# Kernel optimization log

Measured on AMD Instinct MI355X. Metric: run time of the kernel, lower is better.

## Reference

```python
import jax, jax.numpy as jnp
from jax import lax

D_MODEL = 1024
BATCH = 8
SEQ = 2048
DEPTH = 4
DEC_BATCH = 128
DEC_SEQ = 1
PAST_LEN = 8192

HEAD_DIM = 64
N_HEADS = 8
N_KV = 2
GQA_G = N_HEADS // N_KV
WINDOW = 128
BLK = WINDOW
ROPE_THETA = 10000.0
R_HEADS = 4
R_DK = 128
R_DV = 128
HGRN_CHUNK = 64
ATTN_W = N_HEADS * HEAD_DIM
KV_W = N_KV * HEAD_DIM
R_KW = R_HEADS * R_DK
R_VW = R_HEADS * R_DV
MIX_W = ATTN_W + R_VW
P_IN = ATTN_W + 2 * KV_W + 2 * R_KW + 2 * R_VW
N_MEM = 256
X_HEADS = 4
X_HEAD_DIM = D_MODEL // X_HEADS
D_FF = 2816
CONV_W = 3
EPS = 1e-6


def rms_norm(x, g):
    x32 = x.astype(jnp.float32)
    y = x32 * lax.rsqrt(jnp.mean(x32 * x32, axis=-1, keepdims=True) + EPS)
    return (y * g.astype(jnp.float32)).astype(x.dtype)


def rope(x, pos):
    half = HEAD_DIM // 2
    inv_freq = ROPE_THETA ** (-jnp.arange(half, dtype=jnp.float32) / half)
    ang = pos.astype(jnp.float32)[:, None] * inv_freq[None, :]
    cos = jnp.cos(ang)[None, :, None, :]
    sin = jnp.sin(ang)[None, :, None, :]
    x32 = x.astype(jnp.float32)
    x1, x2 = x32[..., :half], x32[..., half:]
    return jnp.concatenate([x1 * cos - x2 * sin, x2 * cos + x1 * sin], axis=-1).astype(x.dtype)


def sink_attention(q, k, v, mask, sink):
    s = jnp.einsum('...qkgd,...skd->...kgqs', q.astype(jnp.float32), k.astype(jnp.float32)) * (HEAD_DIM ** -0.5)
    s = jnp.where(mask, s, -jnp.inf)
    sk = sink.astype(jnp.float32)[..., None, None]
    m = jnp.maximum(jnp.max(s, axis=-1, keepdims=True), sk)
    p = jnp.exp(s - m)
    p = p / (jnp.sum(p, axis=-1, keepdims=True) + jnp.exp(sk - m))
    return jnp.einsum('...kgqs,...skd->...qkgd', p, v.astype(jnp.float32))


def swa_prompt(q, k, v, sink):
    B, L = q.shape[0], q.shape[1]
    nb = L // BLK
    qb = q.reshape(B, nb, BLK, N_KV, GQA_G, HEAD_DIM)
    pad = ((0, 0), (BLK, 0), (0, 0), (0, 0))
    kp = jnp.pad(k, pad).reshape(B, nb + 1, BLK, N_KV, HEAD_DIM)
    vp = jnp.pad(v, pad).reshape(B, nb + 1, BLK, N_KV, HEAD_DIM)
    kb = jnp.concatenate([kp[:, :-1], kp[:, 1:]], axis=2)
    vb = jnp.concatenate([vp[:, :-1], vp[:, 1:]], axis=2)
    qpos = jnp.arange(nb)[:, None] * BLK + jnp.arange(BLK)[None, :]
    kpos = jnp.arange(nb)[:, None] * BLK - BLK + jnp.arange(2 * BLK)[None, :]
    diff = qpos[:, :, None] - kpos[:, None, :]
    mask = (diff >= 0) & (diff <= WINDOW) & (kpos[:, None, :] >= 0)
    mask = mask[None, :, None, None]
    o = sink_attention(qb, kb, vb, mask, sink.reshape(N_KV, GQA_G))
    return o.reshape(B, L, ATTN_W)


def swa_sample(q, k, v, buf_k, buf_v, pos, sink):
    DB, L = q.shape[0], q.shape[1]
    W = buf_k.shape[1]
    kk = jnp.concatenate([buf_k.astype(k.dtype), k], axis=1)
    vv = jnp.concatenate([buf_v.astype(v.dtype), v], axis=1)
    kpos = jnp.concatenate([pos[0] - W + jnp.arange(W, dtype=jnp.int32), pos])
    diff = pos[:, None] - kpos[None, :]
    mask = (diff >= 0) & (diff <= WINDOW)
    o = sink_attention(q.reshape(DB, L, N_KV, GQA_G, HEAD_DIM), kk, vv, mask, sink.reshape(N_KV, GQA_G))
    return o.reshape(DB, L, ATTN_W)


def hgrn_chunked(q, g, k, v, s0, chunk):
    B, L = q.shape[0], q.shape[1]
    n = L // chunk

    def to_chunks(t):
        return jnp.moveaxis(t.reshape(B, n, chunk, t.shape[2], t.shape[3]), 1, 0)

    tril = jnp.tril(jnp.ones((chunk, chunk), dtype=bool))[None, :, :, None, None]

    def step(S, inp):
        qc, gc, kc, vc = inp
        b = jnp.cumsum(gc, axis=1)
        dec = jnp.exp(jnp.where(tril, b[:, :, None] - b[:, None, :], -jnp.inf))
        att = jnp.einsum('btshk,bshk->bhts', qc[:, :, None] * dec, kc)
        o = jnp.einsum('bhts,bshv->bthv', att, vc) + jnp.einsum('bthk,bhkv->bthv', qc * jnp.exp(b), S)
        b_last = b[:, -1]
        S = jnp.exp(b_last)[..., None] * S + jnp.einsum('bshk,bshv->bhkv', kc * jnp.exp(b_last[:, None] - b), vc)
        return S, o

    S, o = lax.scan(step, s0, (to_chunks(q), to_chunks(g), to_chunks(k), to_chunks(v)))
    o = jnp.moveaxis(o, 0, 1).reshape(B, L, R_HEADS, R_DV)
    return o, S


def hgrn_branch(qr, fr, ir, gr, lb_l, gn_l, s0, chunk):
    B, L = qr.shape[0], qr.shape[1]
    lb = lb_l.reshape(R_HEADS, R_DK)
    z = fr.astype(jnp.float32).reshape(B, L, R_HEADS, R_DK)
    logf = jnp.logaddexp(jnp.log(lb), jnp.log1p(-lb) + jax.nn.log_sigmoid(z))
    k = (1.0 - lb) * jax.nn.sigmoid(-z)
    q = jax.nn.silu(qr.astype(jnp.float32)).reshape(B, L, R_HEADS, R_DK)
    v = ir.astype(jnp.float32).reshape(B, L, R_HEADS, R_DV)
    o, S = hgrn_chunked(q, logf, k, v, s0, chunk)
    o = o * lax.rsqrt(jnp.mean(o * o, axis=-1, keepdims=True) + EPS) * gn_l.astype(jnp.float32).reshape(R_HEADS, R_DV)
    o = o.reshape(B, L, R_VW) * jax.nn.silu(gr.astype(jnp.float32))
    return o, S


def token_mixer(h, pos, w_in_l, w_o_l, sink_l, lb_l, gn_l, s0, chunk, buf_k, buf_v):
    B, L = h.shape[0], h.shape[1]
    proj = h @ w_in_l
    offs = [ATTN_W, ATTN_W + KV_W, ATTN_W + 2 * KV_W, ATTN_W + 2 * KV_W + R_KW,
            ATTN_W + 2 * KV_W + 2 * R_KW, ATTN_W + 2 * KV_W + 2 * R_KW + R_VW]
    qa, ka, va, qr, fr, ir, gr = jnp.split(proj, offs, axis=-1)
    qa = rope(qa.reshape(B, L, N_HEADS, HEAD_DIM), pos)
    ka = rope(ka.reshape(B, L, N_KV, HEAD_DIM), pos)
    va = va.reshape(B, L, N_KV, HEAD_DIM)
    if buf_k is None:
        attn = swa_prompt(qa, ka, va, sink_l)
    else:
        attn = swa_sample(qa, ka, va, buf_k, buf_v, pos, sink_l)
    rec, S = hgrn_branch(qr, fr, ir, gr, lb_l, gn_l, s0, chunk)
    mixed = jnp.concatenate([attn, rec], axis=-1).astype(h.dtype) @ w_o_l
    return mixed, ka, va, S


def cross_attention(h, mk, mv, w_xq_l, w_xo_l):
    B, L = h.shape[0], h.shape[1]
    q = (h @ w_xq_l).reshape(B, L, X_HEADS, X_HEAD_DIM)
    s = jnp.einsum('bqhd,bmhd->bhqm', q.astype(jnp.float32), mk.astype(jnp.float32)) * (X_HEAD_DIM ** -0.5)
    p = jax.nn.softmax(s, axis=-1)
    o = jnp.einsum('bhqm,bmhd->bqhd', p, mv.astype(jnp.float32))
    return o.reshape(B, L, D_MODEL).astype(h.dtype) @ w_xo_l


def conv_ffn(h, w_up_l, conv_w_l, conv_b_l, w_down_l, buf):
    u = h @ w_up_l
    L = u.shape[1]
    up = jnp.concatenate([buf.astype(u.dtype), u], axis=1)
    c = conv_b_l
    for j in range(CONV_W):
        c = c + up[:, j:j + L] * conv_w_l[j]
    a, b = jnp.split(c, 2, axis=-1)
    y = (jax.nn.silu(a) * b) @ w_down_l
    return y, up[:, -(CONV_W - 1):]


def setup_inputs(seed: int = 0) -> dict:
    key = jax.random.key(seed)
    ks = jax.random.split(key, 32)
    nrm = jax.random.normal
    f32 = jnp.float32
    w_buf = min(WINDOW, PAST_LEN)

    def gain(k, shape):
        return 1.0 + 0.05 * nrm(k, shape, f32)

    return {
        'x_prompt': nrm(ks[0], (BATCH, SEQ, D_MODEL), f32),
        'x_sample': nrm(ks[1], (DEC_BATCH, DEC_SEQ, D_MODEL), f32),
        'cache_win_k': nrm(ks[2], (DEPTH, DEC_BATCH, w_buf, N_KV, HEAD_DIM), f32),
        'cache_win_v': nrm(ks[3], (DEPTH, DEC_BATCH, w_buf, N_KV, HEAD_DIM), f32),
        'cache_mem_k': nrm(ks[4], (DEPTH, DEC_BATCH, N_MEM, X_HEADS, X_HEAD_DIM), f32),
        'cache_mem_v': nrm(ks[5], (DEPTH, DEC_BATCH, N_MEM, X_HEADS, X_HEAD_DIM), f32),
        'state_hgrn': 0.3 * nrm(ks[6], (DEPTH, DEC_BATCH, R_HEADS, R_DK, R_DV), f32),
        'cache_ffn_conv': nrm(ks[7], (DEPTH, DEC_BATCH, CONV_W - 1, 2 * D_FF), f32),
        'mem_prompt': nrm(ks[8], (BATCH, N_MEM, D_MODEL), f32),
        'w_in': nrm(ks[9], (DEPTH, D_MODEL, P_IN), f32) * D_MODEL ** -0.5,
        'w_o': nrm(ks[10], (DEPTH, MIX_W, D_MODEL), f32) * MIX_W ** -0.5,
        'attn_sinks': 0.5 * nrm(ks[11], (DEPTH, N_HEADS), f32),
        'lb_logits': 0.5 * nrm(ks[12], (DEPTH, R_KW), f32),
        'hgrn_norm': gain(ks[13], (DEPTH, R_VW)),
        'w_xq': nrm(ks[14], (DEPTH, D_MODEL, D_MODEL), f32) * D_MODEL ** -0.5,
        'w_xk': nrm(ks[15], (DEPTH, D_MODEL, D_MODEL), f32) * D_MODEL ** -0.5,
        'w_xv': nrm(ks[16], (DEPTH, D_MODEL, D_MODEL), f32) * D_MODEL ** -0.5,
        'w_xo': nrm(ks[17], (DEPTH, D_MODEL, D_MODEL), f32) * D_MODEL ** -0.5,
        'w_up': nrm(ks[18], (DEPTH, D_MODEL, 2 * D_FF), f32) * D_MODEL ** -0.5,
        'conv_w': nrm(ks[19], (DEPTH, CONV_W, 2 * D_FF), f32) * CONV_W ** -0.5,
        'conv_b': 0.02 * nrm(ks[20], (DEPTH, 2 * D_FF), f32),
        'w_down': nrm(ks[21], (DEPTH, D_FF, D_MODEL), f32) * D_FF ** -0.5,
        'g_pre_mix': gain(ks[22], (DEPTH, D_MODEL)),
        'g_post_mix': gain(ks[23], (DEPTH, D_MODEL)),
        'g_pre_x': gain(ks[24], (DEPTH, D_MODEL)),
        'g_post_x': gain(ks[25], (DEPTH, D_MODEL)),
        'g_mem': gain(ks[26], (DEPTH, D_MODEL)),
        'g_pre_ffn': gain(ks[27], (DEPTH, D_MODEL)),
        'g_post_ffn': gain(ks[28], (DEPTH, D_MODEL)),
    }


def reference(x_prompt, x_sample, cache_win_k, cache_win_v, cache_mem_k, cache_mem_v, state_hgrn, cache_ffn_conv,
              mem_prompt, w_in, w_o, attn_sinks, lb_logits, hgrn_norm, w_xq, w_xk, w_xv, w_xo, w_up, conv_w, conv_b,
              w_down, g_pre_mix, g_post_mix, g_pre_x, g_post_x, g_mem, g_pre_ffn, g_post_ffn):
    c = jnp.cumsum(jax.nn.softmax(lb_logits.astype(jnp.float32), axis=0), axis=0)
    lb = c - c[0:1]

    xp, xs = x_prompt, x_sample
    Bp, Lp = xp.shape[0], xp.shape[1]
    Ls = xs.shape[1]
    pos_p = jnp.arange(Lp, dtype=jnp.int32)
    pos_s = PAST_LEN + jnp.arange(Ls, dtype=jnp.int32)
    n_keep = min(WINDOW, Lp)
    chunk_p = min(HGRN_CHUNK, Lp)

    wkp, wvp, wks, wvs, mkp, mvp, hsp, hss, cvp, cvs = [], [], [], [], [], [], [], [], [], []
    for l in range(DEPTH):
        mp, kp_, vp_, Sp = token_mixer(rms_norm(xp, g_pre_mix[l]), pos_p, w_in[l], w_o[l], attn_sinks[l], lb[l],
                                       hgrn_norm[l], jnp.zeros((Bp, R_HEADS, R_DK, R_DV), jnp.float32), chunk_p,
                                       None, None)
        xp = xp + rms_norm(mp, g_post_mix[l])
        ms, ks_, vs_, Ss = token_mixer(rms_norm(xs, g_pre_mix[l]), pos_s, w_in[l], w_o[l], attn_sinks[l], lb[l],
                                       hgrn_norm[l], state_hgrn[l].astype(jnp.float32), Ls,
                                       cache_win_k[l], cache_win_v[l])
        xs = xs + rms_norm(ms, g_post_mix[l])
        wkp.append(kp_[:, -n_keep:])
        wvp.append(vp_[:, -n_keep:])
        wks.append(ks_)
# ... rest of the reference not shown
```

## Files before the change

### kernel.hip

```cpp
#include <hip/hip_runtime.h>
#include <cstdio>
#include <cstdint>
#include <cmath>
namespace pg8 {
#define PG8_LAS __attribute__((address_space(3)))
typedef unsigned short bf16_t;
typedef short bf16x8 __attribute__((ext_vector_type(8)));
typedef float f32x4 __attribute__((ext_vector_type(4)));
typedef unsigned u32x4 __attribute__((ext_vector_type(4)));
constexpr int BM = 256, BK = 64, HALF = 128, HTB = HALF * BK * 2  , STAGE_BYTES = 8 * HTB, NXCD = 8, WGM = 8;

__host__ __device__ __forceinline__ int lds_byte(int r, int c) { const int st = (r >> 4) * 2 + (c >> 5), rr = r & 15, cc = c & 31, ob = rr * 64 + cc * 2; return st * 1024 + (ob ^ (((ob >> 9) & 1) << 5)); }
__host__ __device__ __forceinline__ void stage_rc(int b, int& R, int& C) { const int st = b / 1024, sb = b % 1024, swz = sb ^ (((sb >> 9) & 1) << 5); R = (st >> 1) * 16 + swz / 64; C = (st & 1) * 32 + (swz % 64) / 2; }
__host__ __device__ __forceinline__ int perm32(int rho) { const int n = rho >> 4, i = rho & 15; return 8 * (i >> 2) + 4 * n + (i & 3); }

struct Unit { int pm, pn; };
struct Gemm { const bf16_t* A; const bf16_t* Bt; int M, N, K; };

struct StaticOrder {
    int nM, nN, nwg, G, c;
    __host__ __device__ void init(int M, int N, int G_, int c_) { nM = M / BM; nN = N / BM; nwg = nM * nN; G = G_; c = c_; }
    __host__ __device__ bool next(int i, Unit& u) const {
        const long L = (long)i * G + c; if (L >= nwg) return false;
        int wgid = (int)L; { const int q = nwg / NXCD, r = nwg % NXCD, xcd = wgid % NXCD, off = wgid / NXCD; wgid = (xcd < r ? xcd * (q + 1) : r * (q + 1) + (xcd - r) * q) + off; }
// ... 77 lines not shown
            PG8_WAIT_V(8); PG8_WAIT_L(0); PG8_BAR; PG8_MMA(0, 0, At, B0); PG8_MMA(0, 1, At, B1); PG8_BAR; PG8_SCHED;
            PG8_LDA(At, 1, 1); PG8_STAGE(PG8_SB(1, 0), b3, voffB); PG8_STAGE(PG8_SB(1, 1), b3 + hstep, voffB); PG8_STAGE(PG8_SA(1, 0), a3, voffA);
            PG8_WAIT_V(8); PG8_WAIT_L(0); PG8_BAR; PG8_MMA(1, 0, At, B0); PG8_MMA(1, 1, At, B1); PG8_BAR; PG8_SCHED;
            } else {
            PG8_LDB(B0, 0, 0); PG8_SCHED; PG8_LDA(At, 0, 0); PG8_STAGE(PG8_SA(1, 1), a1 + hstep, voffA);
            PG8_WAIT_L(8); PG8_BAR; PG8_WAIT_L(0); PG8_MMA(0, 0, At, B0); PG8_BAR; PG8_SCHED;
            PG8_LDB(B1, 0, 1); PG8_STAGE(PG8_SB(0, 0), b2, voffB);
            PG8_BAR; PG8_WAIT_L(0); PG8_MMA(0, 1, At, B1); PG8_BAR;
            PG8_LDA(At, 0, 1); PG8_STAGE(PG8_SA(0, 0), a2, voffA);
            PG8_BAR; PG8_WAIT_L(0); PG8_MMA(1, 0, At, B0); PG8_BAR; PG8_SCHED;
            PG8_STAGE(PG8_SB(0, 1), b2 + hstep, voffB);
            PG8_WAIT_V(6); PG8_BAR; PG8_MMA(1, 1, At, B1); PG8_BAR;
            PG8_LDB(B0, 1, 0); PG8_SCHED; PG8_LDA(At, 1, 0); PG8_STAGE(PG8_SA(0, 1), a2 + hstep, voffA);
            PG8_WAIT_L(8); PG8_BAR; PG8_WAIT_L(0); PG8_MMA(0, 0, At, B0); PG8_BAR; PG8_SCHED;
            PG8_LDB(B1, 1, 1); PG8_STAGE(PG8_SB(1, 0), b3, voffB);
            PG8_BAR; PG8_WAIT_L(0); PG8_MMA(0, 1, At, B1); PG8_BAR;
            PG8_LDA(At, 1, 1); PG8_STAGE(PG8_SA(1, 0), a3, voffA);
            PG8_BAR; PG8_WAIT_L(0); PG8_MMA(1, 0, At, B0); PG8_BAR; PG8_SCHED;
            PG8_STAGE(PG8_SB(1, 1), b3 + hstep, voffB);
            PG8_WAIT_V(6); PG8_BAR; PG8_MMA(1, 1, At, B1); PG8_BAR;
            }
        }
        if constexpr (ALIGN_EPI) { if (wr == 0) PG8_BAR; }
        if constexpr (!Epi::AFTER_DRAIN) { E(acc, cur, wr, wc, fr, fq); S.done(cur); }
        if (!has_next) break;
#pragma unroll
        for (int a = 0; a < 2; ++a)
#pragma unroll
            for (int b = 0; b < 2; ++b)
#pragma unroll
                for (int m = 0; m < 4; ++m)
#pragma unroll
                    for (int n = 0; n < 2; ++n) acc[a][b][m][n] = (f32x4){0.f, 0.f, 0.f, 0.f};
        cur = nxt; cA = nA; cB = nB; ++ui;
        if constexpr (ALIGN_EPI) { if (wr == 1) PG8_BAR; }
    }
    PG8_WAIT_V(0);
    if constexpr (!ALIGN_EPI) { if (wr == 0) PG8_BAR; }
    PG8_BAR;
    if constexpr (Epi::AFTER_DRAIN) { E.fused(acc, cur, wr, wc, fr, fq, lds, wid, lane); S.done(cur); }
#undef PG8_SA
#undef PG8_SB
#undef PG8_STAGE
#undef PG8_LDA
#undef PG8_LDB
#undef PG8_MMA
// ... 90 lines not shown
__device__ __forceinline__ unsigned pk2(float lo, float hi) { return f2bf(lo) | (f2bf(hi) << 16); }
__device__ __forceinline__ float bf2f(unsigned short b) { return __builtin_bit_cast(float, (unsigned)b << 16); }
__device__ __forceinline__ float bflo(unsigned w) { return __builtin_bit_cast(float, w << 16); }
__device__ __forceinline__ float bfhi(unsigned w) { return __builtin_bit_cast(float, w & 0xffff0000u); }
__device__ __forceinline__ float sigmoidf_(float z) { return 1.0f / (1.0f + __expf(-z)); }
__device__ __forceinline__ float siluf_(float z) { return z * __builtin_amdgcn_rcpf(1.0f + __expf(-z)); }
typedef __bf16 bf16x2_t __attribute__((ext_vector_type(2)));
__device__ __forceinline__ unsigned cvtpk(float lo, float hi) { f32x2 v = {lo, hi}; bf16x2_t b = __builtin_convertvector(v, bf16x2_t); return __builtin_bit_cast(unsigned, b); }
#define MFMA32(a, b, c) __builtin_amdgcn_mfma_f32_32x32x16_bf16((a), (b), (c), 0, 0, 0)
#define LDS_BAR() do { asm volatile("s_waitcnt lgkmcnt(0)" ::: "memory"); __builtin_amdgcn_s_barrier(); asm volatile("" ::: "memory"); } while (0)
__device__ __forceinline__ float wave_sum(float v) {
#pragma unroll
    for (int o = 1; o < 64; o <<= 1) v += __shfl_xor(v, o);
    return v;
}
__device__ __forceinline__ float wave_max(float v) {
#pragma unroll
    for (int o = 1; o < 64; o <<= 1) v = fmaxf(v, __shfl_xor(v, o));
    return v;
}

namespace pg8 {
struct EpiF32 {
    static constexpr bool PERM = false, AFTER_DRAIN = false;
    float* O; int ldc;
    __device__ __forceinline__ void operator()(const f32x4 (&acc)[2][2][4][2], const Unit& u, int wr, int wc, int fr, int fq) const {
        const int row0 = u.pm * BM + wr * 64 + fr, col0 = u.pn * BM + wc * 32 + 4 * fq;
#pragma unroll
        for (int ai = 0; ai < 2; ++ai)
#pragma unroll
            for (int m = 0; m < 4; ++m) { float* rowp = O + (size_t)(row0 + ai * HALF + m * 16) * ldc + col0;
#pragma unroll
                for (int bj = 0; bj < 2; ++bj)
#pragma unroll
                    for (int n = 0; n < 2; ++n) *(f32x4*)(rowp + bj * HALF + n * 16) = acc[ai][bj][m][n]; }
    }
};
struct EpiB16 {
    static constexpr bool PERM = true, AFTER_DRAIN = false;
    bf16_t* O; int ldc; float sc; const float* rs;
    __device__ __forceinline__ void operator()(const f32x4 (&acc)[2][2][4][2], const Unit& u, int wr, int wc, int fr, int fq) const {
        const int row0 = u.pm * BM + wr * 64 + fr, col0 = u.pn * BM + wc * 32 + 8 * fq;
#pragma unroll
        for (int ai = 0; ai < 2; ++ai)
#pragma unroll
            for (int m = 0; m < 4; ++m) { const int row = row0 + ai * HALF + m * 16; bf16_t* rowp = O + (size_t)row * ldc + col0; const float s = rs ? sc * rs[row] : sc;
#pragma unroll
                for (int bj = 0; bj < 2; ++bj) { const f32x4 v0 = acc[ai][bj][m][0] * s, v1 = acc[ai][bj][m][1] * s;
                    u32x4 w; w.x = cvt_pk_bf16(v0[0], v0[1]); w.y = cvt_pk_bf16(v0[2], v0[3]); w.z = cvt_pk_bf16(v1[0], v1[1]); w.w = cvt_pk_bf16(v1[2], v1[3]);
                    *(u32x4*)(rowp + bj * HALF) = w; } }
    }
};
struct EpiProj {
    static constexpr bool PERM = true, AFTER_DRAIN = false;
    bf16_t* P; float* LF; const float* lb;
    bf16_t* HQ; bf16_t* HK; bf16_t* HV; float* HLF;
    __device__ __forceinline__ void operator()(const f32x4 (&acc)[2][2][4][2], const Unit& u, int wr, int wc, int fr, int fq) const {
        const int row0 = u.pm * BM + wr * 64 + fr, col0 = u.pn * BM + wc * 32 + 8 * fq;
        const int pn = u.pn;
        const int mode = (pn == 3 || pn == 4 || pn == 9 || pn == 10) ? 1 : ((pn == 5 || pn == 6) ? 2 : 0);
        if (pn >= 3 && pn <= 8 && u.pm < 64) {
            const int grp = (pn - 3) >> 1;
            bf16_t* T16 = HQ + (size_t)grp * ((size_t)NB * 4 * 128 * SEQ);
#pragma unroll
            for (int bj = 0; bj < 2; ++bj) { const int hd = ((pn - 3) & 1) * 2 + bj, k0 = wc * 32 + 8 * fq; const int c = hd * 128 + k0;
                f32x4 l0 = {0.f, 0.f, 0.f, 0.f}, l1 = l0; if (grp == 1) { l0 = *(const f32x4*)(lb + c); l1 = *(const f32x4*)(lb + c + 4); }
#pragma unroll
                for (int ai = 0; ai < 2; ++ai)
#pragma unroll
                    for (int m = 0; m < 4; ++m) { const int row = row0 + ai * HALF + m * 16; const int b_ = row >> 11, t_ = row & 2047;
                        const unsigned base = ((((unsigned)(b_ * 4 + hd) * 32u + (unsigned)(t_ >> 6)) * 4u + (unsigned)((t_ >> 4) & 3)) * 128u + (unsigned)k0) * 16u + (unsigned)(t_ & 15);
#pragma unroll
                        for (int n = 0; n < 2; ++n)
#pragma unroll
                            for (int e = 0; e < 4; ++e) { float z = acc[ai][bj][m][n][e]; const unsigned a = base + (unsigned)(4 * n + e) * 16u;
                                if (grp == 0) { z = z * __builtin_amdgcn_rcpf(1.f + __expf(-z)); T16[a] = (bf16_t)(cvt_pk_bf16(z, 0.f) & 0xffffu); }
                                else if (grp == 2) { T16[a] = (bf16_t)(cvt_pk_bf16(z, 0.f) & 0xffffu); }
// ... 17 lines not shown
                            f0[e] = l0[e] + (1.f - l0[e]) * r0_; k0[e] = (1.f - l0[e]) * ez0 * r0_;
                            f1[e] = l1[e] + (1.f - l1[e]) * r1_; k1[e] = (1.f - l1[e]) * ez1 * r1_; }
#pragma unroll
                        for (int e = 0; e < 4; ++e) { f0[e] = __log2f(f0[e]); f1[e] = __log2f(f1[e]); }
                        *(f32x4*)(LF + row * 512 + c) = f0; *(f32x4*)(LF + row * 512 + c + 4) = f1;
                        u32x4 w; w.x = cvt_pk_bf16(k0[0], k0[1]); w.y = cvt_pk_bf16(k0[2], k0[3]); w.z = cvt_pk_bf16(k1[0], k1[1]); w.w = cvt_pk_bf16(k1[2], k1[3]);
                        *(u32x4*)(P + row * PIN + col0 + bj * HALF) = w; } }
        } else {
#pragma unroll
            for (int ai = 0; ai < 2; ++ai)
#pragma unroll
                for (int m = 0; m < 4; ++m) { bf16_t* rowp = P + (size_t)(row0 + ai * HALF + m * 16) * PIN + col0;
#pragma unroll
                    for (int bj = 0; bj < 2; ++bj) { f32x4 v0 = acc[ai][bj][m][0], v1 = acc[ai][bj][m][1];
                        if (mode == 1) {
#pragma unroll
                            for (int e = 0; e < 4; ++e) { v0[e] = v0[e] * __builtin_amdgcn_rcpf(1.f + __expf(-v0[e])); v1[e] = v1[e] * __builtin_amdgcn_rcpf(1.f + __expf(-v1[e])); } }
                        u32x4 w; w.x = cvt_pk_bf16(v0[0], v0[1]); w.y = cvt_pk_bf16(v0[2], v0[3]); w.z = cvt_pk_bf16(v1[0], v1[1]); w.w = cvt_pk_bf16(v1[2], v1[3]);
                        *(u32x4*)(rowp + bj * HALF) = w; } }
        }
    }
};
struct EpiMemKV {
    static constexpr bool PERM = false, AFTER_DRAIN = false;
    float* OK; float* OV; bf16_t* MK; bf16_t* MVT;
    __device__ __forceinline__ void operator()(const f32x4 (&acc)[2][2][4][2], const Unit& u, int wr, int wc, int fr, int fq) const {
        const int layer = u.pm >> 3, pml = u.pm & 7, pnl = u.pn & 7;
        const int row0 = pml * BM + wr * 64 + fr; const int col0 = (pnl & 3) * BM + wc * 32 + 4 * fq;
        if (pnl < 4) {
            float* O = OK + (size_t)layer * 2048 * 1024; bf16_t* B = MK + (size_t)layer * 2048 * 1024;
#pragma unroll
            for (int ai = 0; ai < 2; ++ai)
#pragma unroll
                for (int m = 0; m < 4; ++m) { const size_t off = (size_t)(row0 + ai * HALF + m * 16) * 1024 + col0;
#pragma unroll
                    for (int bj = 0; bj < 2; ++bj)
#pragma unroll
                        for (int n = 0; n < 2; ++n) { const f32x4 v = acc[ai][bj][m][n]; *(f32x4*)(O + off + bj * HALF + n * 16) = v;
                            v2u w; w.x = cvt_pk_bf16(v[0], v[1]); w.y = cvt_pk_bf16(v[2], v[3]); *(v2u*)(B + off + bj * HALF + n * 16) = w; } }
        } else {
            float* O = OV + (size_t)layer * 2048 * 1024; bf16_t* T = MVT + (size_t)layer * 2048 * 1024;
#pragma unroll
            for (int ai = 0; ai < 2; ++ai)
#pragma unroll
                for (int m = 0; m < 4; ++m) { const int row = row0 + ai * HALF + m * 16; const size_t off = (size_t)row * 1024 + col0; const int b_ = row >> 8, mm = row & 255;
#pragma unroll
                    for (int bj = 0; bj < 2; ++bj)
#pragma unroll
                        for (int n = 0; n < 2; ++n) { const f32x4 v = acc[ai][bj][m][n]; *(f32x4*)(O + off + bj * HALF + n * 16) = v;
                            const int c = col0 + bj * HALF + n * 16; const int hd = c >> 8, d = c & 255;
                            bf16_t* tp = T + ((size_t)(b_ * 4 + hd) * 256 + d) * 256 + mm;
                            const unsigned w0 = cvt_pk_bf16(v[0], v[1]), w1 = cvt_pk_bf16(v[2], v[3]);
                            tp[0] = (bf16_t)(w0 & 0xffffu); tp[256] = (bf16_t)(w0 >> 16); tp[512] = (bf16_t)(w1 & 0xffffu); tp[768] = (bf16_t)(w1 >> 16); } }
        }
    }
};
struct BlockDiagOrder {
    int G, c;
    __device__ __forceinline__ bool next(int i, Unit& u) const { const int L = i * G + c; if (L >= 256) return false; const int layer = L >> 6, r = L & 63; u.pm = layer * 8 + (r & 7); u.pn = layer * 8 + (r >> 3); return true; }
    __device__ __forceinline__ void a_ready(const Unit&) const {}
    __device__ __forceinline__ void done(const Unit&) const {}
};
}
#define XB_TMO      128
#define XB_XCNT(j)  (256  + 64 * (j))
#define XB_XSUB(j)  (1280 + 64 * (j))
#define XB_XGEN(j)  (2304 + 64 * (j))
#define XB_TOP      3328
#define XB_TOPGEN   3392
#define XCD_BAR_WORDS 3456
#define XB_SPIN_CAP (1u << 18)

__device__ __forceinline__ unsigned xb_ld(unsigned* p)              { return __hip_atomic_load(p, __ATOMIC_RELAXED, __HIP_MEMORY_SCOPE_AGENT); }
__device__ __forceinline__ unsigned xb_add(unsigned* p, unsigned v) { return __hip_atomic_fetch_add(p, v, __ATOMIC_RELAXED, __HIP_MEMORY_SCOPE_AGENT); }
__device__ __forceinline__ unsigned xb_xcc_id() { return (unsigned)__builtin_amdgcn_s_getreg((3 << 11) | 20) & 0xFu; }
#define XB_SPIN(cond, bar) do { unsigned _sp = 0; while (cond) { __builtin_amdgcn_s_sleep(1); \
// ... 121 lines not shown
    GAS unsigned long long* o8 = (GAS unsigned long long*)p + lane;
#pragma unroll
    for (int j = 0; j < 4; ++j) o8[64 * j] = (unsigned long long)pk2(v[j].x, v[j].y) | ((unsigned long long)pk2(v[j].z, v[j].w) << 32);
}
__device__ __forceinline__ void row_store_f32(float* p, int lane, const f32x4 (&v)[4]) {
    GAS f32x4* r = (GAS f32x4*)p + lane;
#pragma unroll
    for (int j = 0; j < 4; ++j) r[64 * j] = v[j];
}

__device__ __forceinline__ void p0_prologue(Frame& F) {
    LAS float* scr = (LAS float*)(F.lds + RING_OFF + F.wave * 16384);
    unsigned char* ws = F.ws;
    constexpr int I_IN = 16 * (PIN / 32), I_SQ = 16 * (DM / 32), I_UP = 16 * (UPW / 32), I_DN = (DFF / 64) * (DM / 32);
    constexpr int I_LAYER = I_IN + 5 * I_SQ + I_UP + I_DN;
    for (int it = F.gw; it < DEPTH * I_LAYER; it += F.ngw) {
        const int l = it / I_LAYER; int r = it % I_LAYER;
        if (r < I_IN) { p0_transpose_item(F.in[IN_WIN] + (size_t)l * DM * PIN, DM, PIN, (bf16*)(ws + WS_WIN) + (size_t)l * PIN * DM, 0, scr, r, F.lane); continue; } r -= I_IN;
        if (r < I_SQ) { p0_transpose_item(F.in[IN_WO] + (size_t)l * DM * DM, DM, DM, (bf16*)(ws + WS_WO) + (size_t)l * DM * DM, 0, scr, r, F.lane); continue; } r -= I_SQ;
        if (r < I_SQ) { p0_transpose_item(F.in[IN_WXQ] + (size_t)l * DM * DM, DM, DM, (bf16*)(ws + WS_WXQ) + (size_t)l * DM * DM, 0, scr, r, F.lane, F.in[IN_GPX] + l * DM); continue; } r -= I_SQ;
        if (r < I_SQ) { p0_transpose_item(F.in[IN_WXK] + (size_t)l * DM * DM, DM, DM, (bf16*)(ws + WS_WXKV) + (size_t)l * 2 * DM * DM, 0, scr, r, F.lane); continue; } r -= I_SQ;
        if (r < I_SQ) { p0_transpose_item(F.in[IN_WXV] + (size_t)l * DM * DM, DM, DM, (bf16*)(ws + WS_WXKV) + (size_t)l * 2 * DM * DM, DM, scr, r, F.lane); continue; } r -= I_SQ;
        if (r < I_SQ) { p0_transpose_item(F.in[IN_WXO] + (size_t)l * DM * DM, DM, DM, (bf16*)(ws + WS_WXO) + (size_t)l * DM * DM, 0, scr, r, F.lane); continue; } r -= I_SQ;
        if (r < I_UP) { p0_transpose_item(F.in[IN_WUP] + (size_t)l * DM * UPW, DM, UPW, (bf16*)(ws + WS_WUP) + (size_t)l * UPW * DM, 0, scr, r, F.lane, F.in[IN_GPF] + l * DM); continue; } r -= I_UP;
        p0_transpose_item(F.in[IN_WDN] + (size_t)l * DFF * DM, DFF, DM, (bf16*)(ws + WS_WDN) + (size_t)l * DM * DFF, 0, scr, r, F.lane);
    }
    {
        f32x4 g[4]; row_load(F.in[IN_GPM], F.lane, g);
        for (int m = F.gw; m < MR; m += F.ngw) {
            const float* src = (m < MP) ? F.in[IN_XP] + (size_t)m * DM : F.in[IN_XS] + (size_t)(m - MP) * DM;
            f32x4 v[4]; row_load(src, F.lane, v);
            row_store_bf16((bf16*)(ws + WS_X) + (size_t)m * DM, F.lane, v);
            const float r = rsqrtf(row_ss(v) * (1.f / DM) + EPS);
#pragma unroll
            for (int j = 0; j < 4; ++j) v[j] = v[j] * r * g[j];
            row_store_bf16((bf16*)(ws + WS_XN) + (size_t)m * DM, F.lane, v);
        }
    }
    for (int m = F.gw; m < NB * NMEM; m += F.ngw) {
        f32x4 v[4]; row_load(F.in[IN_MEM] + (size_t)m * DM, F.lane, v);
        const float r = rsqrtf(row_ss(v) * (1.f / DM) + EPS);
        for (int l = 0; l < DEPTH; ++l) { f32x4 g[4], o[4]; row_load(F.in[IN_GMEM] + (size_t)l * DM, F.lane, g);
#pragma unroll
            for (int j = 0; j < 4; ++j) o[j] = v[j] * r * g[j];
            row_store_bf16((bf16*)(ws + WS_MEMN) + ((size_t)l * 2048 + m) * DM, F.lane, o); }
    }
    {
// ... 32 lines not shown
__device__ __forceinline__ void norm_phase(Frame& F, const float* gpost, const float* gpre, bool final_) {
    unsigned char* ws = F.ws;
    f32x4 gq[4], gp[4]; row_load(gpost, F.lane, gq); row_load(gpre ? gpre : gpost, F.lane, gp);
    const bool xn_ = gpre != nullptr;
    const bf16* Y = (const bf16*)(ws + WS_Y); const bf16* X = (const bf16*)(ws + WS_X);
    const int rbeg = F.vcu * 65, rend = (rbeg + 65 < MR) ? rbeg + 65 : MR;
    for (int m = rbeg + F.wave; m < rend; m += 16) {
        const int m2 = m + 8; const bool two = m2 < rend;
        f32x4 y0[4], x0[4], y1[4], x1[4];
        row_load_bf16(Y + (size_t)m * DM, F.lane, y0); row_load_bf16(X + (size_t)m * DM, F.lane, x0);
        if (two) { row_load_bf16(Y + (size_t)m2 * DM, F.lane, y1); row_load_bf16(X + (size_t)m2 * DM, F.lane, x1); }
        norm_row(F, m, y0, x0, gq, gp, final_, xn_);
        if (two) norm_row(F, m2, y1, x1, gq, gp, final_, xn_);
    }
}

__device__ __forceinline__ void unpack8(const v4u w, float (&f)[8]) {
    f[0] = bflo(w.x); f[1] = bfhi(w.x); f[2] = bflo(w.y); f[3] = bfhi(w.y); f[4] = bflo(w.z); f[5] = bfhi(w.z); f[6] = bflo(w.w); f[7] = bfhi(w.w);
}
__device__ __forceinline__ void load8f(const float* p, float (&f)[8]) { const f32x4 a = *(const f32x4*)p, b = *(const f32x4*)(p + 4); f[0] = a.x; f[1] = a.y; f[2] = a.z; f[3] = a.w; f[4] = b.x; f[5] = b.y; f[6] = b.z; f[7] = b.w; }

__device__ __forceinline__ void conv_phase(Frame& F, int l) {
    unsigned char* ws = F.ws;
    const bf16* U = (const bf16*)(ws + WS_U); bf16* Gb = (bf16*)(ws + WS_G);
    const float* cw = F.in[IN_CW] + (size_t)l * 3 * UPW; const float* cb = F.in[IN_CB] + (size_t)l * UPW;
    const float* cfc = F.in[IN_CFC] + (size_t)l * DB * 2 * UPW;
    const int gt = blockIdx.x * NTHR + F.tid; constexpr int nthr = GRID * NTHR;
    constexpr int NCG = DFF / 8;
    constexpr int RG = 8;
    constexpr int N_P = (MP / RG) * NCG, N_S = MS * NCG;
    constexpr int PER_BLK = (MP / RG / GRID) * NCG;
    for (int j = F.tid; j < PER_BLK + (N_S + GRID - 1) / GRID; j += NTHR) {
        const bool samp = j >= PER_BLK;
        int rg, cg;
        if (!samp) { rg = F.vcu * (MP / RG / GRID) + j / NCG; cg = j % NCG; }
        else { const int is_ = (j - PER_BLK) * GRID + (int)blockIdx.x; if (is_ >= N_S) continue; rg = is_ / NCG; cg = is_ % NCG; }
        const int c0 = cg * 8;
        float wa[3][8], wb[3][8], ba[8], bb[8];
#pragma unroll
        for (int j = 0; j < 3; ++j) { load8f(cw + j * UPW + c0, wa[j]); load8f(cw + j * UPW + DFF + c0, wb[j]); }
        load8f(cb + c0, ba); load8f(cb + DFF + c0, bb);
        if (samp) {
            const int m0 = MP + rg; const float* c = cfc + (size_t)rg * 2 * UPW;
            float a2[8], a1[8], b2[8], b1[8], a0[8], b0[8];
            load8f(c + c0, a2); load8f(c + DFF + c0, b2); load8f(c + UPW + c0, a1); load8f(c + UPW + DFF + c0, b1);
            unpack8(*(const v4u*)(U + (size_t)m0 * UPW + c0), a0); unpack8(*(const v4u*)(U + (size_t)m0 * UPW + DFF + c0), b0);
            float o[8];
#pragma unroll
            for (int e = 0; e < 8; ++e) { const float a = ba[e] + wa[0][e] * a2[e] + wa[1][e] * a1[e] + wa[2][e] * a0[e]; const float b = bb[e] + wb[0][e] * b2[e] + wb[1][e] * b1[e] + wb[2][e] * b0[e]; o[e] = siluf_(a) * b; }
            *(v4u*)(Gb + (size_t)m0 * DFF + c0) = (v4u){cvtpk(o[0], o[1]), cvtpk(o[2], o[3]), cvtpk(o[4], o[5]), cvtpk(o[6], o[7])};
        } else {
            const int m0 = rg * RG; const bool first = (m0 % SEQ) == 0;
            v4u ra[RG + 2], rb[RG + 2];
#pragma unroll
            for (int r = 0; r < RG + 2; ++r) { const int mm = (first && r < 2) ? m0 : m0 + r - 2;
                ra[r] = *(const v4u*)(U + (size_t)mm * UPW + c0); rb[r] = *(const v4u*)(U + (size_t)mm * UPW + DFF + c0); }
            if (first) { ra[0] = (v4u){0u, 0u, 0u, 0u}; ra[1] = ra[0]; rb[0] = ra[0]; rb[1] = ra[0]; }
            float a2[8], a1[8], b2[8], b1[8];
            unpack8(ra[0], a2); unpack8(ra[1], a1); unpack8(rb[0], b2); unpack8(rb[1], b1);
#pragma unroll
            for (int r = 0; r < RG; ++r) {
                float a0[8], b0[8], o[8]; unpack8(ra[r + 2], a0); unpack8(rb[r + 2], b0);
#pragma unroll
                for (int e = 0; e < 8; ++e) { const float a = ba[e] + wa[0][e] * a2[e] + wa[1][e] * a1[e] + wa[2][e] * a0[e]; const float b = bb[e] + wb[0][e] * b2[e] + wb[1][e] * b1[e] + wb[2][e] * b0[e];
                    o[e] = siluf_(a) * b; a2[e] = a1[e]; a1[e] = a0[e]; b2[e] = b1[e]; b1[e] = b0[e]; }
                *(v4u*)(Gb + (size_t)(m0 + r) * DFF + c0) = (v4u){cvtpk(o[0], o[1]), cvtpk(o[2], o[3]), cvtpk(o[4], o[5]), cvtpk(o[6], o[7])};
            }
        }
    }
    float* ocp = F.out + O_CP + (size_t)l * NB * 2 * UPW; float* ocs = F.out + O_CS + (size_t)l * DB * 2 * UPW;
    for (int i = gt; i < NB * 2 * UPW; i += nthr) { const int b = i / (2 * UPW), j = (i / UPW) % 2, c = i % UPW; ocp[i] = bf2f(U[(size_t)(b * SEQ + SEQ - 2 + j) * UPW + c]); }
    for (int i = gt; i < DB * 2 * UPW; i += nthr) { const int s = i / (2 * UPW), j = (i / UPW) % 2, c = i % UPW;
        ocs[i] = (j == 0) ? cfc[(size_t)s * 2 * UPW + UPW + c] : bf2f(U[(size_t)(MP + s) * UPW + c]); }
}

__device__ __forceinline__ void xattn_unit_sample(Frame& F, int l, int s, int h) {
    unsigned char* ws = F.ws; const bf16* QX = (const bf16*)(ws + WS_QX); bf16* OX = (bf16*)(ws + WS_OX);
    const int lane = F.lane, wave = F.wave, m = MP + s;
    LAS float* scl = (LAS float*)(F.lds + RING_OFF); LAS float* part = scl + 256;
    const v2u qw = *(const v2u*)(QX + (size_t)m * DM + h * 256 + 4 * lane);
    const f32x4 q = {bflo(qw.x), bfhi(qw.x), bflo(qw.y), bfhi(qw.y)};
    const GAS f32x4* CK = (const GAS f32x4*)(F.in[IN_CMK] + ((size_t)(l * DB + s) * 256 + 32 * wave) * DM + h * 256) + lane;
    const GAS f32x4* CV = (const GAS f32x4*)(F.in[IN_CMV] + ((size_t)(l * DB + s) * 256 + 32 * wave) * DM + h * 256) + lane;
    LDS_BAR();
    {
        f32x4 k[32];
#pragma unroll
        for (int i = 0; i < 32; ++i) k[i] = CK[(size_t)i * (DM / 4)];
#pragma unroll
        for (int i = 0; i < 32; ++i) { const float d = wave_sum((k[i].x * q.x + k[i].y * q.y) + (k[i].z * q.z + k[i].w * q.w)); if (lane == 0) scl[32 * wave + i] = d; }
    }
    f32x4 v[32];
#pragma unroll
    for (int i = 0; i < 32; ++i) v[i] = CV[(size_t)i * (DM / 4)];
    LDS_BAR();
    float mx, inv;
// ... 739 lines not shown
            SEAM(pb + 5);
        }
        if (EN_XATTN && IN(pb + 6)) { FRESH();
          _Pragma("unroll 1") for (int rep_ = 0; rep_ <= DUP_XATTN; ++rep_) { FRESH();
            if ((bx >> 3) & 1) for (int u = bx; u < DB * 4; u += F.G) xattn_unit_sample(F, l, u >> 2, u & 3);
            _Pragma("unroll 1") for (int r2_ = 0; r2_ <= DUP_XP; ++r2_) { FRESH(); for (int u = F.vcu; u < NB * 4 * 8; u += F.G) xattn_unit_prompt(F, l, u >> 5, (u >> 3) & 3, u & 7); }
            if (!((bx >> 3) & 1)) for (int u = bx; u < DB * 4; u += F.G) xattn_unit_sample(F, l, u >> 2, u & 3);
            _Pragma("unroll 1") for (int r2_ = 0; r2_ < DUP_XS; ++r2_) { FRESH(); for (int u = bx; u < DB * 4; u += F.G) xattn_unit_sample(F, l, u >> 2, u & 3); }
          }
            SEAM(pb + 6);
        }
        if (EN_XO && IN(pb + 7)) { FRESH();
            sample_slice_gemm<DM>(F, (const bf16*)(ws + WS_OX) + (size_t)MP * DM, (const bf16*)(ws + WS_WXO) + (size_t)l * DM * DM, nullptr, (bf16*)(ws + WS_Y), 1.f);
            pg8::Gemm g{(const pg8::bf16_t*)(ws + WS_OX), (const pg8::bf16_t*)(ws + WS_WXO) + (size_t)l * DM * DM, MP, DM, DM};
            pg8::StaticOrder S; S.init(MP, DM, F.G, bx);
            pg8::EpiB16 E{(pg8::bf16_t*)(ws + WS_Y), DM, 1.0f, nullptr};
            pg8::gemm_phase<pg8::EpiB16, pg8::StaticOrder, true, true>(F.lds + RING_OFF, g, S, E, F.wave);
            SEAM(pb + 7);
        }
        if (EN_NORM && IN(pb + 8)) { FRESH(); norm_phase(F, F.in[IN_GQX] + l * DM, nullptr, false); SEAM(pb + 8); }
        if (EN_UP && IN(pb + 9)) { FRESH();
            pg8::Gemm g{(const pg8::bf16_t*)(ws + WS_X), (const pg8::bf16_t*)(ws + WS_WUP) + (size_t)l * UPW * DM, MT, UPW, DM};
            pg8::StaticOrder S; S.init(MT, UPW, F.G, bx);
            pg8::EpiB16 E{(pg8::bf16_t*)(ws + WS_U), UPW, 1.0f, (const float*)(ws + WS_RS)};
            _Pragma("unroll 1") for (int rep_ = 0; rep_ <= DUP_UP; ++rep_) pg8::gemm_phase<pg8::EpiB16, pg8::StaticOrder, true, true>(F.lds + RING_OFF, g, S, E, F.wave);
            SEAM(pb + 9);
        }
        if (EN_CONV && IN(pb + 10)) { FRESH(); _Pragma("unroll 1") for (int rep_ = 0; rep_ <= DUP_CONV; ++rep_) { FRESH(); conv_phase(F, l); } SEAM(pb + 10); }
        if (EN_DOWN && IN(pb + 11)) { FRESH();
            sample_slice_gemm<DFF>(F, (const bf16*)(ws + WS_G) + (size_t)MP * DFF, (const bf16*)(ws + WS_WDN) + (size_t)l * DM * DFF, nullptr, (bf16*)(ws + WS_Y), 1.f);
            pg8::Gemm g{(const pg8::bf16_t*)(ws + WS_G), (const pg8::bf16_t*)(ws + WS_WDN) + (size_t)l * DM * DFF, MP, DM, DFF};
            pg8::StaticOrder S; S.init(MP, DM, F.G, bx);
            pg8::EpiB16 E{(pg8::bf16_t*)(ws + WS_Y), DM, 1.0f, nullptr};
            _Pragma("unroll 1") for (int rep_ = 0; rep_ <= DUP_DOWN; ++rep_) pg8::gemm_phase<pg8::EpiB16, pg8::StaticOrder, true, true>(F.lds + RING_OFF, g, S, E, F.wave);
            SEAM(pb + 11);
        }
        if (EN_NORM && IN(pb + 12)) { FRESH(); norm_phase(F, F.in[IN_GQF] + l * DM, F.in[IN_GPM] + (l + 1 < DEPTH ? l + 1 : 0) * DM, l == DEPTH - 1); SEAM(pb + 12); }
    }
#undef IN
#undef SEAM
}

extern "C" void kernel_launch(void* const* d_in, const int* in_sizes, int n_in, void* d_out, int out_size, void* d_ws, size_t ws_size, hipStream_t stream) {
    static int grid = 0;
    if (grid == 0) {
        if (n_in != 29 || (size_t)out_size != O_END || ws_size < WS_END) { fprintf(stderr, "kernel_launch: unexpected shapes (n_in %d out %d ws %zu need %zu)\n", n_in, out_size, ws_size, (size_t)WS_END); grid = -1; return; }
        int dev = 0, cus = 0, per_cu = 0;
        if (hipGetDevice(&dev) != hipSuccess || hipDeviceGetAttribute(&cus, hipDeviceAttributeMultiprocessorCount, dev) != hipSuccess) { grid = -1; return; }
// ... 18 lines not shown
```

Baseline: 3.541 ms.

## Fuse causal depthwise conv and SiLU gating into up-projection GEMM epilogue

The up-projection GEMM epilogue now applies the row RMS scale, then computes the width-3 causal conv and SiLU gate in registers. Previous rows come from DPP lane shifts inside each 64-row wave tile, and the result is written straight to the gated buffer. Only the boundary rows of each tile are saved to a small side buffer. Up-projection weight columns are reordered so that each 256-wide tile holds matching gate and value halves. The separate conv phase now only finishes the tile-seam rows, the sample rows and the cache outputs. This removes a full write and reread of the large up-projection activation, at the cost of a heavier epilogue and more complex indexing.

```diff
diff --git a/kernel.hip b/kernel.hip
--- a/kernel.hip
+++ b/kernel.hip
@@ -123,6 +123,16 @@
             }
         }
         if constexpr (ALIGN_EPI) { if (wr == 0) PG8_BAR; }
+        if constexpr (Epi::ROWSCALE) {
+#pragma unroll
+            for (int a = 0; a < 2; ++a)
+#pragma unroll
+                for (int m = 0; m < 4; ++m) { const float s_ = E.rs[cur.pm * BM + a * HALF + wr * 64 + m * 16 + fr];
+#pragma unroll
+                    for (int b = 0; b < 2; ++b)
+#pragma unroll
+                        for (int n = 0; n < 2; ++n) acc[a][b][m][n] = acc[a][b][m][n] * s_; }
+        }
         if constexpr (!Epi::AFTER_DRAIN) { E(acc, cur, wr, wc, fr, fq); S.done(cur); }
         if (!has_next) break;
 #pragma unroll
@@ -259,7 +269,7 @@
 
 namespace pg8 {
 struct EpiF32 {
-    static constexpr bool PERM = false, AFTER_DRAIN = false;
+    static constexpr bool PERM = false, AFTER_DRAIN = false, ROWSCALE = false;
     float* O; int ldc;
     __device__ __forceinline__ void operator()(const f32x4 (&acc)[2][2][4][2], const Unit& u, int wr, int wc, int fr, int fq) const {
         const int row0 = u.pm * BM + wr * 64 + fr, col0 = u.pn * BM + wc * 32 + 4 * fq;
@@ -274,7 +284,7 @@
     }
 };
 struct EpiB16 {
-    static constexpr bool PERM = true, AFTER_DRAIN = false;
+    static constexpr bool PERM = true, AFTER_DRAIN = false, ROWSCALE = false;
     bf16_t* O; int ldc; float sc; const float* rs;
     __device__ __forceinline__ void operator()(const f32x4 (&acc)[2][2][4][2], const Unit& u, int wr, int wc, int fr, int fq) const {
         const int row0 = u.pm * BM + wr * 64 + fr, col0 = u.pn * BM + wc * 32 + 8 * fq;
@@ -289,7 +299,7 @@
     }
 };
 struct EpiProj {
-    static constexpr bool PERM = true, AFTER_DRAIN = false;
+    static constexpr bool PERM = true, AFTER_DRAIN = false, ROWSCALE = false;
     bf16_t* P; float* LF; const float* lb;
     bf16_t* HQ; bf16_t* HK; bf16_t* HV; float* HLF;
     __device__ __forceinline__ void operator()(const f32x4 (&acc)[2][2][4][2], const Unit& u, int wr, int wc, int fr, int fq) const {
@@ -353,7 +363,7 @@
     }
 };
 struct EpiMemKV {
-    static constexpr bool PERM = false, AFTER_DRAIN = false;
+    static constexpr bool PERM = false, AFTER_DRAIN = false, ROWSCALE = false;
     float* OK; float* OV; bf16_t* MK; bf16_t* MVT;
     __device__ __forceinline__ void operator()(const f32x4 (&acc)[2][2][4][2], const Unit& u, int wr, int wc, int fr, int fq) const {
         const int layer = u.pm >> 3, pml = u.pm & 7, pnl = u.pn & 7;
@@ -383,6 +393,55 @@
                             bf16_t* tp = T + ((size_t)(b_ * 4 + hd) * 256 + d) * 256 + mm;
                             const unsigned w0 = cvt_pk_bf16(v[0], v[1]), w1 = cvt_pk_bf16(v[2], v[3]);
                             tp[0] = (bf16_t)(w0 & 0xffffu); tp[256] = (bf16_t)(w0 >> 16); tp[512] = (bf16_t)(w1 & 0xffffu); tp[768] = (bf16_t)(w1 >> 16); } }
+        }
+    }
+};
+
+template <int CTRL> __device__ __forceinline__ float dppf(float x) { return __builtin_bit_cast(float, __builtin_amdgcn_update_dpp(0, __builtin_bit_cast(int, x), CTRL, 0xf, 0xf, true)); }
+struct EpiUpConv {
+    static constexpr bool PERM = true, AFTER_DRAIN = false, ROWSCALE = true;
+    bf16_t* G; bf16_t* UB; bf16_t* US; const float* rs; const float* cw; const float* cb;
+    __device__ __forceinline__ void operator()(const f32x4 (&acc)[2][2][4][2], const Unit& u, int wr, int wc, int fr, int fq) const {
+        const int c0 = u.pn * 128 + wc * 32 + 8 * fq;
+        if (u.pm == 64) {
+#pragma unroll
+            for (int m = 0; m < 4; ++m) { bf16_t* rowp = US + (size_t)(wr * 64 + m * 16 + fr) * UPW + c0;
+#pragma unroll
+                for (int bj = 0; bj < 2; ++bj) { const f32x4 v0 = acc[0][bj][m][0], v1 = acc[0][bj][m][1];
+                    u32x4 w; w.x = cvt_pk_bf16(v0[0], v0[1]); w.y = cvt_pk_bf16(v0[2], v0[3]); w.z = cvt_pk_bf16(v1[0], v1[1]); w.w = cvt_pk_bf16(v1[2], v1[3]);
+                    *(u32x4*)(rowp + bj * DFF) = w; } }
+            return;
+        }
+        const float k1 = (fr == 0) ? 1.f : 0.f, k2 = (fr < 2) ? 1.f : 0.f;
+#pragma unroll
+        for (int n = 0; n < 2; ++n) {
+            const int cc = c0 + 4 * n;
+            const f32x4 wa0 = *(const f32x4*)(cw + cc), wa1 = *(const f32x4*)(cw + UPW + cc), wa2 = *(const f32x4*)(cw + 2 * UPW + cc), ba = *(const f32x4*)(cb + cc);
+            const f32x4 wb0 = *(const f32x4*)(cw + DFF + cc), wb1 = *(const f32x4*)(cw + UPW + DFF + cc), wb2 = *(const f32x4*)(cw + 2 * UPW + DFF + cc), bb = *(const f32x4*)(cb + DFF + cc);
+#pragma unroll
+            for (int ai = 0; ai < 2; ++ai) {
+                const int blk = u.pm * 4 + ai * 2 + wr, rowbase = u.pm * BM + ai * HALF + wr * 64;
+                const bool seqstart = ((u.pm & 7) == 0) && ai == 0 && wr == 0;
+#pragma unroll
+                for (int m = 0; m < 4; ++m) {
+                    const f32x4 ca = acc[ai][0][m][n], cv = acc[ai][1][m][n];
+                    f32x4 g;
+#pragma unroll
+                    for (int e = 0; e < 4; ++e) {
+                        float a1 = dppf<0x111>(ca[e]), a2 = dppf<0x112>(ca[e]), b1 = dppf<0x111>(cv[e]), b2 = dppf<0x112>(cv[e]);
+                        if (m > 0) { const float pa = acc[ai][0][m - 1][n][e], pb = acc[ai][1][m - 1][n][e];
+                            a1 += k1 * dppf<0x121>(pa); a2 += k2 * dppf<0x122>(pa); b1 += k1 * dppf<0x121>(pb); b2 += k2 * dppf<0x122>(pb); }
+                        const float A = ba[e] + wa0[e] * a2 + wa1[e] * a1 + wa2[e] * ca[e];
+                        const float B = bb[e] + wb0[e] * b2 + wb1[e] * b1 + wb2[e] * cv[e];
+                        g[e] = A * __builtin_amdgcn_rcpf(1.f + __expf(-A)) * B;
+                    }
+                    const int row = rowbase + 16 * m + fr;
+                    if (m > 0 || fr >= 2 || seqstart) { v2u w; w.x = cvt_pk_bf16(g[0], g[1]); w.y = cvt_pk_bf16(g[2], g[3]); *(v2u*)(G + (size_t)row * DFF + cc) = w; }
+                    if ((m == 3 && fr >= 14) || (m == 0 && fr < 2)) { const int slot = (m == 3) ? fr - 14 : 2 + fr; bf16_t* up = UB + ((size_t)(blk * 4 + slot)) * UPW + cc;
+                        v2u wa_; wa_.x = cvt_pk_bf16(ca[0], ca[1]); wa_.y = cvt_pk_bf16(ca[2], ca[3]); *(v2u*)up = wa_;
+                        v2u wb_; wb_.x = cvt_pk_bf16(cv[0], cv[1]); wb_.y = cvt_pk_bf16(cv[2], cv[3]); *(v2u*)(up + DFF) = wb_; }
+                }
+            }
         }
     }
 };
@@ -550,7 +609,9 @@
         if (r < I_SQ) { p0_transpose_item(F.in[IN_WXK] + (size_t)l * DM * DM, DM, DM, (bf16*)(ws + WS_WXKV) + (size_t)l * 2 * DM * DM, 0, scr, r, F.lane); continue; } r -= I_SQ;
         if (r < I_SQ) { p0_transpose_item(F.in[IN_WXV] + (size_t)l * DM * DM, DM, DM, (bf16*)(ws + WS_WXKV) + (size_t)l * 2 * DM * DM, DM, scr, r, F.lane); continue; } r -= I_SQ;
         if (r < I_SQ) { p0_transpose_item(F.in[IN_WXO] + (size_t)l * DM * DM, DM, DM, (bf16*)(ws + WS_WXO) + (size_t)l * DM * DM, 0, scr, r, F.lane); continue; } r -= I_SQ;
-        if (r < I_UP) { p0_transpose_item(F.in[IN_WUP] + (size_t)l * DM * UPW, DM, UPW, (bf16*)(ws + WS_WUP) + (size_t)l * UPW * DM, 0, scr, r, F.lane, F.in[IN_GPF] + l * DM); continue; } r -= I_UP;
+        if (r < I_UP) { const int n0_ = 32 * (r % (UPW / 32));
+            const int cA_ = n0_ < DFF ? n0_ : n0_ - DFF; const int dst_ = 256 * (cA_ / 128) + (cA_ % 128) + (n0_ < DFF ? 0 : 128);
+            p0_transpose_item(F.in[IN_WUP] + (size_t)l * DM * UPW, DM, UPW, (bf16*)(ws + WS_WUP) + (size_t)l * UPW * DM, dst_ - n0_, scr, r, F.lane, F.in[IN_GPF] + l * DM); continue; } r -= I_UP;
         p0_transpose_item(F.in[IN_WDN] + (size_t)l * DFF * DM, DFF, DM, (bf16*)(ws + WS_WDN) + (size_t)l * DM * DFF, 0, scr, r, F.lane);
     }
     {
@@ -629,56 +690,43 @@
 
 __device__ __forceinline__ void conv_phase(Frame& F, int l) {
     unsigned char* ws = F.ws;
-    const bf16* U = (const bf16*)(ws + WS_U); bf16* Gb = (bf16*)(ws + WS_G);
+    const bf16* UB = (const bf16*)(ws + WS_U); const bf16* US = UB + (size_t)256 * 4 * UPW; bf16* Gb = (bf16*)(ws + WS_G);
     const float* cw = F.in[IN_CW] + (size_t)l * 3 * UPW; const float* cb = F.in[IN_CB] + (size_t)l * UPW;
     const float* cfc = F.in[IN_CFC] + (size_t)l * DB * 2 * UPW;
     const int gt = blockIdx.x * NTHR + F.tid; constexpr int nthr = GRID * NTHR;
     constexpr int NCG = DFF / 8;
-    constexpr int RG = 8;
-    constexpr int N_P = (MP / RG) * NCG, N_S = MS * NCG;
-    constexpr int PER_BLK = (MP / RG / GRID) * NCG;
-    for (int j = F.tid; j < PER_BLK + (N_S + GRID - 1) / GRID; j += NTHR) {
-        const bool samp = j >= PER_BLK;
-        int rg, cg;
-        if (!samp) { rg = F.vcu * (MP / RG / GRID) + j / NCG; cg = j % NCG; }
-        else { const int is_ = (j - PER_BLK) * GRID + (int)blockIdx.x; if (is_ >= N_S) continue; rg = is_ / NCG; cg = is_ % NCG; }
-        const int c0 = cg * 8;
+    constexpr int N_P = 256 * 2 * NCG, N_S = MS * NCG;
+    for (int it = gt; it < N_P + N_S; it += nthr) {
+        const bool samp = it >= N_P; const int it2 = samp ? it - N_P : it;
+        const int cg = it2 % NCG, c0 = cg * 8;
         float wa[3][8], wb[3][8], ba[8], bb[8];
 #pragma unroll
         for (int j = 0; j < 3; ++j) { load8f(cw + j * UPW + c0, wa[j]); load8f(cw + j * UPW + DFF + c0, wb[j]); }
         load8f(cb + c0, ba); load8f(cb + DFF + c0, bb);
+        float a2[8], a1[8], b2[8], b1[8], a0[8], b0[8]; int grow;
         if (samp) {
-            const int m0 = MP + rg; const float* c = cfc + (size_t)rg * 2 * UPW;
-            float a2[8], a1[8], b2[8], b1[8], a0[8], b0[8];
+            const int sr = it2 / NCG; grow = MP + sr; const float* c = cfc + (size_t)sr * 2 * UPW;
             load8f(c + c0, a2); load8f(c + DFF + c0, b2); load8f(c + UPW + c0, a1); load8f(c + UPW + DFF + c0, b1);
-            unpack8(*(const v4u*)(U + (size_t)m0 * UPW + c0), a0); unpack8(*(const v4u*)(U + (size_t)m0 * UPW + DFF + c0), b0);
-            float o[8];
-#pragma unroll
-            for (int e = 0; e < 8; ++e) { const float a = ba[e] + wa[0][e] * a2[e] + wa[1][e] * a1[e] + wa[2][e] * a0[e]; const float b = bb[e] + wb[0][e] * b2[e] + wb[1][e] * b1[e] + wb[2][e] * b0[e]; o[e] = siluf_(a) * b; }
-            *(v4u*)(Gb + (size_t)m0 * DFF + c0) = (v4u){cvtpk(o[0], o[1]), cvtpk(o[2], o[3]), cvtpk(o[4], o[5]), cvtpk(o[6], o[7])};
+            unpack8(*(const v4u*)(US + (size_t)sr * UPW + c0), a0); unpack8(*(const v4u*)(US + (size_t)sr * UPW + DFF + c0), b0);
         } else {
-            const int m0 = rg * RG; const bool first = (m0 % SEQ) == 0;
-            v4u ra[RG + 2], rb[RG + 2];
-#pragma unroll
-            for (int r = 0; r < RG + 2; ++r) { const int mm = (first && r < 2) ? m0 : m0 + r - 2;
-                ra[r] = *(const v4u*)(U + (size_t)mm * UPW + c0); rb[r] = *(const v4u*)(U + (size_t)mm * UPW + DFF + c0); }
-            if (first) { ra[0] = (v4u){0u, 0u, 0u, 0u}; ra[1] = ra[0]; rb[0] = ra[0]; rb[1] = ra[0]; }
-            float a2[8], a1[8], b2[8], b1[8];
-            unpack8(ra[0], a2); unpack8(ra[1], a1); unpack8(rb[0], b2); unpack8(rb[1], b1);
-#pragma unroll
-            for (int r = 0; r < RG; ++r) {
-                float a0[8], b0[8], o[8]; unpack8(ra[r + 2], a0); unpack8(rb[r + 2], b0);
-#pragma unroll
-                for (int e = 0; e < 8; ++e) { const float a = ba[e] + wa[0][e] * a2[e] + wa[1][e] * a1[e] + wa[2][e] * a0[e]; const float b = bb[e] + wb[0][e] * b2[e] + wb[1][e] * b1[e] + wb[2][e] * b0[e];
-                    o[e] = siluf_(a) * b; a2[e] = a1[e]; a1[e] = a0[e]; b2[e] = b1[e]; b1[e] = b0[e]; }
-                *(v4u*)(Gb + (size_t)(m0 + r) * DFF + c0) = (v4u){cvtpk(o[0], o[1]), cvtpk(o[2], o[3]), cvtpk(o[4], o[5]), cvtpk(o[6], o[7])};
-            }
-        }
+            const int k = it2 / (2 * NCG), j = (it2 / NCG) & 1;
+            if ((k & 31) == 0) continue;
+            grow = 64 * k + j;
+            const bf16* r2 = UB + ((size_t)((k - 1) * 4 + j)) * UPW;
+            const bf16* r1 = j ? UB + ((size_t)(k * 4 + 2)) * UPW : UB + ((size_t)((k - 1) * 4 + 1)) * UPW;
+            const bf16* r0 = UB + ((size_t)(k * 4 + 2 + j)) * UPW;
+            unpack8(*(const v4u*)(r2 + c0), a2); unpack8(*(const v4u*)(r2 + DFF + c0), b2); unpack8(*(const v4u*)(r1 + c0), a1); unpack8(*(const v4u*)(r1 + DFF + c0), b1);
+            unpack8(*(const v4u*)(r0 + c0), a0); unpack8(*(const v4u*)(r0 + DFF + c0), b0);
+        }
+        float o[8];
+#pragma unroll
+        for (int e = 0; e < 8; ++e) { const float a = ba[e] + wa[0][e] * a2[e] + wa[1][e] * a1[e] + wa[2][e] * a0[e]; const float b = bb[e] + wb[0][e] * b2[e] + wb[1][e] * b1[e] + wb[2][e] * b0[e]; o[e] = siluf_(a) * b; }
+        *(v4u*)(Gb + (size_t)grow * DFF + c0) = (v4u){cvtpk(o[0], o[1]), cvtpk(o[2], o[3]), cvtpk(o[4], o[5]), cvtpk(o[6], o[7])};
     }
     float* ocp = F.out + O_CP + (size_t)l * NB * 2 * UPW; float* ocs = F.out + O_CS + (size_t)l * DB * 2 * UPW;
-    for (int i = gt; i < NB * 2 * UPW; i += nthr) { const int b = i / (2 * UPW), j = (i / UPW) % 2, c = i % UPW; ocp[i] = bf2f(U[(size_t)(b * SEQ + SEQ - 2 + j) * UPW + c]); }
+    for (int i = gt; i < NB * 2 * UPW; i += nthr) { const int b = i / (2 * UPW), j = (i / UPW) % 2, c = i % UPW; ocp[i] = bf2f(UB[((size_t)((b * 32 + 31) * 4 + j)) * UPW + c]); }
     for (int i = gt; i < DB * 2 * UPW; i += nthr) { const int s = i / (2 * UPW), j = (i / UPW) % 2, c = i % UPW;
-        ocs[i] = (j == 0) ? cfc[(size_t)s * 2 * UPW + UPW + c] : bf2f(U[(size_t)(MP + s) * UPW + c]); }
+        ocs[i] = (j == 0) ? cfc[(size_t)s * 2 * UPW + UPW + c] : bf2f(US[(size_t)s * UPW + c]); }
 }
 
 __device__ __forceinline__ void xattn_unit_sample(Frame& F, int l, int s, int h) {
@@ -1464,8 +1512,8 @@
         if (EN_UP && IN(pb + 9)) { FRESH();
             pg8::Gemm g{(const pg8::bf16_t*)(ws + WS_X), (const pg8::bf16_t*)(ws + WS_WUP) + (size_t)l * UPW * DM, MT, UPW, DM};
             pg8::StaticOrder S; S.init(MT, UPW, F.G, bx);
-            pg8::EpiB16 E{(pg8::bf16_t*)(ws + WS_U), UPW, 1.0f, (const float*)(ws + WS_RS)};
-            _Pragma("unroll 1") for (int rep_ = 0; rep_ <= DUP_UP; ++rep_) pg8::gemm_phase<pg8::EpiB16, pg8::StaticOrder, true, true>(F.lds + RING_OFF, g, S, E, F.wave);
+            pg8::EpiUpConv E{(pg8::bf16_t*)(ws + WS_G), (pg8::bf16_t*)(ws + WS_U), (pg8::bf16_t*)(ws + WS_U) + (size_t)256 * 4 * UPW, (const float*)(ws + WS_RS), F.in[IN_CW] + (size_t)l * 3 * UPW, F.in[IN_CB] + (size_t)l * UPW};
+            pg8::gemm_phase<pg8::EpiUpConv, pg8::StaticOrder, true, true>(F.lds + RING_OFF, g, S, E, F.wave);
             SEAM(pb + 9);
         }
         if (EN_CONV && IN(pb + 10)) { FRESH(); _Pragma("unroll 1") for (int rep_ = 0; rep_ <= DUP_CONV; ++rep_) { FRESH(); conv_phase(F, l); } SEAM(pb + 10); }
```

Result: faster. 3.403 ms (-3.9%).
